# Kernel optimization log

Measured on AMD Instinct MI355X. Metric: run time of the kernel, lower is better.

## Reference

```python
"""One hybrid decoder layer (Hymba-style parallel head groups) with DeepNorm post-normalisation.

Input  x: (BATCH, SEQ, D_MODEL) float32 residual stream.
Output  : (BATCH, SEQ, D_MODEL).

Per layer:
  proj = x @ W_in  (one combined projection; columns split among head groups)
    group A (8 heads): differential attention, partial rotary (first quarter of each sub-head dims)
    group B (8 heads): MoBA block-sparse attention (blocks of 256, top-3 past blocks + own causal block,
                       selected blocks gathered), partial rotary (first quarter of head dims)
  mix = concat(A, B) @ W_out
  x = LayerNorm(alpha * x + mix)
  ffn = W_down( silu(causal_dwconv3(x W_gate)) * (x W_val) )
  x = LayerNorm(alpha * x + ffn)
"""
import math
import jax, jax.numpy as jnp
from jax import lax
import numpy as np

D_MODEL = 2048
BATCH = 4
SEQ = 4096
DEPTH = 1

HEAD_DIM = 128
N_HEADS_TOTAL = D_MODEL // HEAD_DIM
N_DIFF_HEADS = N_HEADS_TOTAL // 2
N_MOBA_HEADS = N_HEADS_TOTAL - N_DIFF_HEADS
DIFF_SUB = HEAD_DIM // 2
DIFF_W = N_DIFF_HEADS * HEAD_DIM
MOBA_W = N_MOBA_HEADS * HEAD_DIM
MIX_W = DIFF_W + MOBA_W
IN_COLS = 3 * DIFF_W + 3 * MOBA_W
ROPE_THETA = 500000.0
ROT_FRACTION = 4
MOBA_BLOCK = 256
MOBA_TOPK = 3
MOBA_Q_CHUNK = 32
DIFF_Q_CHUNK = 128
FFN_DIM = 5632
CONV_W = 3
LN_EPS = 1e-5
RMS_EPS = 1e-5
DEEPNORM_ALPHA = (2.0 * DEPTH) ** 0.25
DEEPNORM_BETA = (8.0 * DEPTH) ** -0.25
DIFF_SCALE = DIFF_SUB ** -0.5
MOBA_SCALE = HEAD_DIM ** -0.5


def rope_tables(seq, rot_dim):
    inv = 1.0 / (ROPE_THETA ** (jnp.arange(0, rot_dim, 2, dtype=jnp.float32) / rot_dim))
    pos = jnp.arange(seq, dtype=jnp.float32)
    ang = pos[:, None] * inv[None, :]
    return jnp.cos(ang), jnp.sin(ang)


def apply_partial_rope(x, cos, sin):
    half = cos.shape[-1]
    rot = 2 * half
    x1, x2, xp = x[..., :half], x[..., half:rot], x[..., rot:]
    c = cos.astype(x.dtype)
    s = sin.astype(x.dtype)
    return jnp.concatenate([x1 * c - x2 * s, x2 * c + x1 * s, xp], axis=-1)


def layer_norm(x, g, b):
    xf = x.astype(jnp.float32)
    mu = jnp.mean(xf, axis=-1, keepdims=True)
    var = jnp.mean(jnp.square(xf - mu), axis=-1, keepdims=True)
    y = (xf - mu) * lax.rsqrt(var + LN_EPS)
    return (y * g.astype(jnp.float32) + b.astype(jnp.float32)).astype(x.dtype)


def diff_attention(q, k, v, lam, lam_init, subln_g, cos, sin):
    B, S = q.shape[0], q.shape[1]
    H = N_DIFF_HEADS
    q = q.reshape(B, S, H, 2, DIFF_SUB).transpose(0, 2, 3, 1, 4)
    k = k.reshape(B, S, H, 2, DIFF_SUB).transpose(0, 2, 3, 1, 4)
    v = v.reshape(B, S, H, HEAD_DIM).transpose(0, 2, 1, 3)
    q = apply_partial_rope(q, cos, sin)
    k = apply_partial_rope(k, cos, sin)
    C = DIFF_Q_CHUNK
    nq = S // C
    q_blocks = jnp.moveaxis(q.reshape(B, H, 2, nq, C, DIFF_SUB), 3, 0)
    kpos = jnp.arange(S)

    def one_block(args):
        q_blk, i = args
        s = jnp.einsum('bhjcd,bhjkd->bhjck', q_blk, k,
                       preferred_element_type=jnp.float32) * DIFF_SCALE
        qpos = i * C + jnp.arange(C)
        s = jnp.where(kpos[None, :] <= qpos[:, None], s, -jnp.inf)
        p = jax.nn.softmax(s, axis=-1)
        a = p[:, :, 0] - lam * p[:, :, 1]
        return jnp.einsum('bhck,bhkd->bhcd', a.astype(v.dtype), v)

    o = lax.map(one_block, (q_blocks, jnp.arange(nq)))
    o = jnp.moveaxis(o, 0, 2).reshape(B, H, S, HEAD_DIM)
    of = o.astype(jnp.float32)
    of = of * lax.rsqrt(jnp.mean(jnp.square(of), axis=-1, keepdims=True) + RMS_EPS)
    of = of * subln_g.astype(jnp.float32) * (1.0 - lam_init)
    return of.astype(v.dtype).transpose(0, 2, 1, 3).reshape(B, S, DIFF_W)


def moba_attention(q, k, v, cos, sin):
    B, S = q.shape[0], q.shape[1]
    H = N_MOBA_HEADS
    q = q.reshape(B, S, H, HEAD_DIM).transpose(0, 2, 1, 3)
    k = k.reshape(B, S, H, HEAD_DIM).transpose(0, 2, 1, 3)
    v = v.reshape(B, S, H, HEAD_DIM).transpose(0, 2, 1, 3)
    q = apply_partial_rope(q, cos, sin)
    k = apply_partial_rope(k, cos, sin)
    NB = -(-S // MOBA_BLOCK)
    S_pad = NB * MOBA_BLOCK
    K_SEL = min(MOBA_TOPK, NB)
    pad = ((0, 0), (0, 0), (0, S_pad - S), (0, 0))
    k_pad = jnp.pad(k, pad)
    v_pad = jnp.pad(v, pad)
    kb = k_pad.reshape(B, H, NB, MOBA_BLOCK, HEAD_DIM)
    vb = v_pad.reshape(B, H, NB, MOBA_BLOCK, HEAD_DIM)
    counts = jnp.minimum(MOBA_BLOCK, S - jnp.arange(NB) * MOBA_BLOCK).astype(jnp.float32)
    kmean = jnp.sum(kb.astype(jnp.float32), axis=3) / counts[None, None, :, None]
    gate = jnp.einsum('bhsd,bhnd->bhsn', q.astype(jnp.float32), kmean)
    qblk = jnp.arange(S) // MOBA_BLOCK
    past = jnp.arange(NB)[None, :] < qblk[:, None]
    gate = jnp.where(past, gate, -jnp.inf)
    top_val, top_idx = lax.top_k(gate, K_SEL)
    top_valid = jnp.isfinite(top_val)

    C = MOBA_Q_CHUNK
    nc = S // C
    q_c = jnp.moveaxis(q.reshape(B, H, nc, C, HEAD_DIM), 2, 0)
    idx_c = jnp.moveaxis(top_idx.reshape(B, H, nc, C, K_SEL), 2, 0)
    val_c = jnp.moveaxis(top_valid.reshape(B, H, nc, C, K_SEL), 2, 0)
    bi = jnp.arange(B)[:, None, None, None]
    hi = jnp.arange(H)[None, :, None, None]

    def one_chunk(args):
        qc, ic, vc, i = args
        start = i * C
        blk_start = (start // MOBA_BLOCK) * MOBA_BLOCK
        k_own = lax.dynamic_slice_in_dim(k_pad, blk_start, MOBA_BLOCK, axis=2)
        v_own = lax.dynamic_slice_in_dim(v_pad, blk_start, MOBA_BLOCK, axis=2)
        qpos = start + jnp.arange(C)
        kpos = blk_start + jnp.arange(MOBA_BLOCK)
        s_own = jnp.einsum('bhcd,bhkd->bhck', qc, k_own,
                           preferred_element_type=jnp.float32) * MOBA_SCALE
        s_own = jnp.where(kpos[None, :] <= qpos[:, None], s_own, -jnp.inf)
        k_sel = kb[bi, hi, ic]
        v_sel = vb[bi, hi, ic]
        s_sel = jnp.einsum('bhcd,bhcjkd->bhcjk', qc, k_sel,
                           preferred_element_type=jnp.float32) * MOBA_SCALE
        s_sel = jnp.where(vc[..., None], s_sel, -jnp.inf)
        s_sel = s_sel.reshape(B, H, C, K_SEL * MOBA_BLOCK)
        p = jax.nn.softmax(jnp.concatenate([s_own, s_sel], axis=-1), axis=-1)
        p_own = p[..., :MOBA_BLOCK].astype(v.dtype)
        p_sel = p[..., MOBA_BLOCK:].reshape(B, H, C, K_SEL, MOBA_BLOCK).astype(v.dtype)
        return (jnp.einsum('bhck,bhkd->bhcd', p_own, v_own)
                + jnp.einsum('bhcjk,bhcjkd->bhcd', p_sel, v_sel))

    o = lax.map(one_chunk, (q_c, idx_c, val_c, jnp.arange(nc)))
    o = jnp.moveaxis(o, 0, 2).reshape(B, H, S, HEAD_DIM)
    return o.transpose(0, 2, 1, 3).reshape(B, S, MOBA_W)


def conv_ffn(h, w_up, conv_w, conv_b, w_down):
    u = h @ w_up
    g, val = u[..., :FFN_DIM], u[..., FFN_DIM:]
    S = h.shape[1]
    gp = jnp.pad(g, ((0, 0), (CONV_W - 1, 0), (0, 0)))
    gc = conv_b + sum(conv_w[j] * gp[:, j:j + S] for j in range(CONV_W))
    return (jax.nn.silu(gc) * val) @ w_down


def setup_inputs(seed: int = 0) -> dict:
    key = jax.random.key(seed)
    ks = jax.random.split(key, 16)
    f32 = jnp.float32
    x = jax.random.normal(ks[0], (BATCH, SEQ, D_MODEL), f32)
    w_in = jax.random.normal(ks[1], (DEPTH, D_MODEL, IN_COLS), f32) * D_MODEL ** -0.5
    col_scale = np.ones((IN_COLS,), np.float32)
    col_scale[2 * DIFF_W:3 * DIFF_W] = DEEPNORM_BETA
    col_scale[3 * DIFF_W + 2 * MOBA_W:] = DEEPNORM_BETA
    w_in = w_in * jnp.asarray(col_scale)
    lambda_q1 = jax.random.normal(ks[2], (DEPTH, DIFF_SUB), f32) * 0.1
    lambda_k1 = jax.random.normal(ks[3], (DEPTH, DIFF_SUB), f32) * 0.1
    lambda_q2 = jax.random.normal(ks[4], (DEPTH, DIFF_SUB), f32) * 0.1
    lambda_k2 = jax.random.normal(ks[5], (DEPTH, DIFF_SUB), f32) * 0.1
    subln_g = 1.0 + 0.02 * jax.random.normal(ks[6], (DEPTH, HEAD_DIM), f32)
    w_out = jax.random.normal(ks[7], (DEPTH, MIX_W, D_MODEL), f32) * (MIX_W ** -0.5 * DEEPNORM_BETA)
    ln1_g = 1.0 + 0.02 * jax.random.normal(ks[8], (DEPTH, D_MODEL), f32)
    ln1_b = 0.02 * jax.random.normal(ks[9], (DEPTH, D_MODEL), f32)
    w_up = jax.random.normal(ks[10], (DEPTH, D_MODEL, 2 * FFN_DIM), f32) * (D_MODEL ** -0.5 * DEEPNORM_BETA)
    conv_w = jax.random.normal(ks[11], (DEPTH, CONV_W, FFN_DIM), f32) * CONV_W ** -0.5
    conv_b = 0.02 * jax.random.normal(ks[12], (DEPTH, FFN_DIM), f32)
    w_down = jax.random.normal(ks[13], (DEPTH, FFN_DIM, D_MODEL), f32) * (FFN_DIM ** -0.5 * DEEPNORM_BETA)
    ln2_g = 1.0 + 0.02 * jax.random.normal(ks[14], (DEPTH, D_MODEL), f32)
    ln2_b = 0.02 * jax.random.normal(ks[15], (DEPTH, D_MODEL), f32)
    return {"x": x, "w_in": w_in, "lambda_q1": lambda_q1, "lambda_k1": lambda_k1,
            "lambda_q2": lambda_q2, "lambda_k2": lambda_k2, "subln_g": subln_g,
            "w_out": w_out, "ln1_g": ln1_g, "ln1_b": ln1_b, "w_up": w_up,
            "conv_w": conv_w, "conv_b": conv_b, "w_down": w_down,
            "ln2_g": ln2_g, "ln2_b": ln2_b}


def reference(x, w_in, lambda_q1, lambda_k1, lambda_q2, lambda_k2, subln_g, w_out,
              ln1_g, ln1_b, w_up, conv_w, conv_b, w_down, ln2_g, ln2_b):
    S = x.shape[1]
    cos_d, sin_d = rope_tables(S, DIFF_SUB // ROT_FRACTION)
    cos_m, sin_m = rope_tables(S, HEAD_DIM // ROT_FRACTION)
    h = x
    for l in range(DEPTH):
        lam_init = 0.8 - 0.6 * math.exp(-0.3 * l)
        lam = (jnp.exp(jnp.sum(lambda_q1[l].astype(jnp.float32) * lambda_k1[l].astype(jnp.float32)))
               - jnp.exp(jnp.sum(lambda_q2[l].astype(jnp.float32) * lambda_k2[l].astype(jnp.float32)))
               + lam_init)
        proj = h @ w_in[l]
        o0 = 0
        q_d = proj[..., o0:o0 + DIFF_W]; o0 += DIFF_W
        k_d = proj[..., o0:o0 + DIFF_W]; o0 += DIFF_W
        v_d = proj[..., o0:o0 + DIFF_W]; o0 += DIFF_W
        q_m = proj[..., o0:o0 + MOBA_W]; o0 += MOBA_W
        k_m = proj[..., o0:o0 + MOBA_W]; o0 += MOBA_W
        v_m = proj[..., o0:o0 + MOBA_W]
        a_out = diff_attention(q_d, k_d, v_d, lam, lam_init, subln_g[l], cos_d, sin_d)
        b_out = moba_attention(q_m, k_m, v_m, cos_m, sin_m)
        mix = jnp.concatenate([a_out, b_out], axis=-1) @ w_out[l]
        h = layer_norm(DEEPNORM_ALPHA * h + mix, ln1_g[l], ln1_b[l])
        f = conv_ffn(h, w_up[l], conv_w[l], conv_b[l], w_down[l])
        h = layer_norm(DEEPNORM_ALPHA * h + f, ln2_g[l], ln2_b[l])
    return h
```

## Files before the change

kernel.hip:

```cpp
#include <hip/hip_runtime.h>
#include <hip/hip_cooperative_groups.h>
#include <cstdio>
#include <cstdint>
#include <cmath>
namespace cg = cooperative_groups;
#ifndef MK_N_LAUNCHES
#define MK_N_LAUNCHES 1
#endif
namespace pg8 {
#define PG8_LAS __attribute__((address_space(3)))
typedef unsigned short bf16_t;
typedef short bf16x8 __attribute__((ext_vector_type(8)));
typedef float f32x4 __attribute__((ext_vector_type(4)));
typedef unsigned u32x4 __attribute__((ext_vector_type(4)));
constexpr int BM = 256, BK = 64, HALF = 128, HTB = HALF * BK * 2  , STAGE_BYTES = 8 * HTB, NXCD = 8, WGM = 8;

__host__ __device__ __forceinline__ int lds_byte(int r, int c) { const int st = (r >> 4) * 2 + (c >> 5), rr = r & 15, cc = c & 31, ob = rr * 64 + cc * 2; return st * 1024 + (ob ^ (((ob >> 9) & 1) << 5)); }
__host__ __device__ __forceinline__ void stage_rc(int b, int& R, int& C) { const int st = b / 1024, sb = b % 1024, swz = sb ^ (((sb >> 9) & 1) << 5); R = (st >> 1) * 16 + swz / 64; C = (st & 1) * 32 + (swz % 64) / 2; }
__host__ __device__ __forceinline__ int perm32(int rho) { const int n = rho >> 4, i = rho & 15; return 8 * (i >> 2) + 4 * n + (i & 3); }

struct Unit { int pm, pn; };
struct Gemm { const bf16_t* A; const bf16_t* Bt; int M, N, K, lda; };

struct StaticOrder {
// ... 214 lines not shown
        for (int t = 0; t < nt; t += 2) {
            const bool last = (t == nt - 2);
            const char* a1 = cA + (size_t)(t + 1) * kstep;
            const char* a2 = last ? nA : cA + (size_t)(t + 2) * kstep; const char* b2 = last ? nB : cB + (size_t)(t + 2) * kstep;
            const char* a3 = a2 + kstep; const char* b3 = b2 + kstep;
            if (last && has_next) S.a_ready(nxt);
            if constexpr (SP2) {
            PG8_LDB(B0, 0, 0); PG8_LDB(B1, 0, 1); PG8_SCHED; PG8_LDA(At, 0, 0); PG8_STAGE(PG8_SA(1, 1), a1 + hstepA, voffA);
            PG8_WAIT_V(8); PG8_WAIT_L(0); PG8_BAR; PG8_MMA(0, 0, At, B0); PG8_MMA(0, 1, At, B1); PG8_BAR; PG8_SCHED;
            PG8_LDA(At, 0, 1); PG8_STAGE(PG8_SB(0, 0), b2, voffB); PG8_STAGE(PG8_SB(0, 1), b2 + hstepB, voffB); PG8_STAGE(PG8_SA(0, 0), a2, voffA);
            PG8_WAIT_V(8); PG8_WAIT_L(0); PG8_BAR; PG8_MMA(1, 0, At, B0); PG8_MMA(1, 1, At, B1); PG8_BAR; PG8_SCHED;
            PG8_LDB(B0, 1, 0); PG8_LDB(B1, 1, 1); PG8_SCHED; PG8_LDA(At, 1, 0); PG8_STAGE(PG8_SA(0, 1), a2 + hstepA, voffA);
            PG8_WAIT_V(8); PG8_WAIT_L(0); PG8_BAR; PG8_MMA(0, 0, At, B0); PG8_MMA(0, 1, At, B1); PG8_BAR; PG8_SCHED;
            PG8_LDA(At, 1, 1); PG8_STAGE(PG8_SB(1, 0), b3, voffB); PG8_STAGE(PG8_SB(1, 1), b3 + hstepB, voffB); PG8_STAGE(PG8_SA(1, 0), a3, voffA);
            PG8_WAIT_V(8); PG8_WAIT_L(0); PG8_BAR; PG8_MMA(1, 0, At, B0); PG8_MMA(1, 1, At, B1); PG8_BAR; PG8_SCHED;
            } else {
            PG8_LDB(B0, 0, 0); PG8_SCHED; PG8_LDA(At, 0, 0); PG8_STAGE(PG8_SA(1, 1), a1 + hstepA, voffA);
            PG8_WAIT_L(8); PG8_BAR; PG8_WAIT_L(0); PG8_MMA(0, 0, At, B0); PG8_BAR; PG8_SCHED;
            PG8_LDB(B1, 0, 1); PG8_STAGE(PG8_SB(0, 0), b2, voffB);
            PG8_BAR; PG8_WAIT_L(0); PG8_MMA(0, 1, At, B1); PG8_BAR;
            PG8_LDA(At, 0, 1); PG8_STAGE(PG8_SA(0, 0), a2, voffA);
            PG8_BAR; PG8_WAIT_L(0); PG8_MMA(1, 0, At, B0); PG8_BAR; PG8_SCHED;
            PG8_STAGE(PG8_SB(0, 1), b2 + hstepB, voffB);
            PG8_WAIT_V(6); PG8_BAR; PG8_MMA(1, 1, At, B1); PG8_BAR;
            PG8_LDB(B0, 1, 0); PG8_SCHED; PG8_LDA(At, 1, 0); PG8_STAGE(PG8_SA(0, 1), a2 + hstepA, voffA);
            PG8_WAIT_L(8); PG8_BAR; PG8_WAIT_L(0); PG8_MMA(0, 0, At, B0); PG8_BAR; PG8_SCHED;
            PG8_LDB(B1, 1, 1); PG8_STAGE(PG8_SB(1, 0), b3, voffB);
            PG8_BAR; PG8_WAIT_L(0); PG8_MMA(0, 1, At, B1); PG8_BAR;
            PG8_LDA(At, 1, 1); PG8_STAGE(PG8_SA(1, 0), a3, voffA);
            PG8_BAR; PG8_WAIT_L(0); PG8_MMA(1, 0, At, B0); PG8_BAR; PG8_SCHED;
            PG8_STAGE(PG8_SB(1, 1), b3 + hstepB, voffB);
            PG8_WAIT_V(6); PG8_BAR; PG8_MMA(1, 1, At, B1); PG8_BAR;
            }
        }
        if constexpr (ALIGN_EPI) { if (wr == 0) PG8_BAR; }
        if constexpr (!Epi::AFTER_DRAIN) { E(acc, cur, wr, wc, fr, fq); S.done(cur); }
        if (!has_next) break;
#pragma unroll
        for (int a = 0; a < 2; ++a)
#pragma unroll
            for (int b = 0; b < 2; ++b)
#pragma unroll
                for (int m = 0; m < 4; ++m)
#pragma unroll
                    for (int n = 0; n < 2; ++n) acc[a][b][m][n] = (f32x4){0.f, 0.f, 0.f, 0.f};
        cur = nxt; cA = nA; cB = nB; ++ui;
        if constexpr (ALIGN_EPI) { if (wr == 1) PG8_BAR; }
    }
    PG8_WAIT_V(0);
    if constexpr (!ALIGN_EPI) { if (wr == 0) PG8_BAR; }
    PG8_BAR;
    if constexpr (Epi::AFTER_DRAIN) { E.fused(acc, cur, wr, wc, fr, fq, lds, wid, lane); S.done(cur); }
#undef PG8_SA
#undef PG8_SB
#undef PG8_STAGE
#undef PG8_LDA
#undef PG8_LDB
#undef PG8_MMA
#undef PG8_WAIT_V
#undef PG8_WAIT_L
#undef PG8_BAR
#undef PG8_SCHED
}
}
namespace att {
#define LAS __attribute__((address_space(3)))
typedef unsigned short bf16_t;
typedef short bf16x8 __attribute__((ext_vector_type(8)));
typedef short s16x4 __attribute__((ext_vector_type(4)));
typedef float f32x4 __attribute__((ext_vector_type(4)));
typedef float f32x16 __attribute__((ext_vector_type(16)));
typedef unsigned u32x4 __attribute__((ext_vector_type(4)));
typedef unsigned u32x2 __attribute__((ext_vector_type(2)));
constexpr int PITCH = 6144;
constexpr int AOP = 2048;
constexpr int OFF_K = 0, OFF_V = 32768, OFF_KM = 65536, OFF_SLOT = 65536 + 8192;
constexpr float NEG = -1.0e30f;
__device__ __forceinline__ int toff(int row, int ch) { return 2048 * (row >> 3) + 512 * (ch >> 2) + 64 * (row & 7) + 16 * ((ch & 3) ^ ((row >> 2) & 3)); }
__device__ __forceinline__ float xsum32(float v) { auto rr = __builtin_amdgcn_permlane32_swap(__float_as_uint(v), __float_as_uint(v), false, false); return __uint_as_float(rr[0]) + __uint_as_float(rr[1]); }
__device__ __forceinline__ float xmax32(float v) { auto rr = __builtin_amdgcn_permlane32_swap(__float_as_uint(v), __float_as_uint(v), false, false); return fmaxf(__uint_as_float(rr[0]), __uint_as_float(rr[1])); }
__device__ __forceinline__ float bf2f(short x) { return __uint_as_float(((unsigned)(unsigned short)x) << 16); }
__device__ __forceinline__ s16x4 vtr(LAS const unsigned char* p) { typedef short v4i16_t __attribute__((ext_vector_type(4))); return __builtin_bit_cast(s16x4, __builtin_amdgcn_ds_read_tr16_b64_v4i16((LAS v4i16_t*)p)); }

struct TileRegs { u32x4 k0, k1, v0, v1; };
__device__ __forceinline__ void tile_load(TileRegs& R, const bf16_t* Kg, const bf16_t* Vg, int tid) {
    const int r0 = tid >> 4, ch = tid & 15;
    R.k0 = *(const u32x4*)(Kg + (size_t)r0 * PITCH + 8 * ch); R.k1 = *(const u32x4*)(Kg + (size_t)(r0 + 32) * PITCH + 8 * ch);
    R.v0 = *(const u32x4*)(Vg + (size_t)r0 * PITCH + 8 * ch); R.v1 = *(const u32x4*)(Vg + (size_t)(r0 + 32) * PITCH + 8 * ch);
}
__device__ __forceinline__ void tile_store(const TileRegs& R, LAS unsigned char* kb, LAS unsigned char* vb, int tid) {
    const int r0 = tid >> 4, ch = tid & 15, o0 = toff(r0, ch);
    *(LAS u32x4*)(kb + o0) = R.k0; *(LAS u32x4*)(kb + o0 + 8192) = R.k1;
    *(LAS u32x4*)(vb + o0) = R.v0; *(LAS u32x4*)(vb + o0 + 8192) = R.v1;
}

template <int NS>
__device__ __forceinline__ void tile_compute(f32x16 (&o)[4], float& m, float& l, const bf16x8 (&qf)[NS], LAS const unsigned char* kb, LAS const unsigned char* vb,
                                             int kch0, int lane, bool causal, int qd, bool lane_sel) {
    const int l32 = lane & 31, hi = lane >> 5;
    const int kx = (l32 >> 2) & 3;
    LAS const unsigned char* kbase0 = kb + 2048 * (l32 >> 3) + 64 * (l32 & 7) + 512 * (kch0 >> 2) + 16 * (hi ^ kx);
    LAS const unsigned char* kbase1 = kb + 2048 * (l32 >> 3) + 64 * (l32 & 7) + 512 * (kch0 >> 2) + 16 * ((2 + hi) ^ kx);
    f32x16 st[2];
#pragma unroll
    for (int b = 0; b < 2; ++b) {
#pragma unroll
        for (int r = 0; r < 16; ++r) st[b][r] = 0.f;
#pragma unroll
        for (int s = 0; s < NS; ++s) {
            const bf16x8 kf = *(LAS const bf16x8*)(((s & 1) ? kbase1 : kbase0) + 8192 * b + 512 * (s >> 1));
            st[b] = __builtin_amdgcn_mfma_f32_32x32x16_bf16(kf, qf[s], st[b], 0, 0, 0);
        }
        __builtin_amdgcn_sched_barrier(0);
    }
    if (causal) {
#pragma unroll
        for (int b = 0; b < 2; ++b)
#pragma unroll
            for (int r = 0; r < 16; ++r) { const int key = 32 * b + (r & 3) + 8 * (r >> 2) + 4 * hi; if (key > qd) st[b][r] = NEG; }
    }
#pragma unroll
    for (int b = 0; b < 2; ++b)
#pragma unroll
        for (int r = 0; r < 16; ++r) st[b][r] = lane_sel ? st[b][r] : NEG;
    float rmax = st[0][0];
#pragma unroll
    for (int b = 0; b < 2; ++b)
#pragma unroll
        for (int r = 0; r < 16; ++r) rmax = fmaxf(rmax, st[b][r]);
    rmax = xmax32(rmax);
    const float mn = fmaxf(m, rmax);
    const float al = __builtin_amdgcn_exp2f(m - mn);
    m = mn;
    float sum = 0.f;
#pragma unroll
    for (int b = 0; b < 2; ++b)
#pragma unroll
        for (int r = 0; r < 16; ++r) { const float p = __builtin_amdgcn_exp2f(st[b][r] - mn); st[b][r] = p; sum += p; }
    l = l * al + sum;
#pragma unroll
    for (int d = 0; d < 4; ++d) o[d] = o[d] * al;
    bf16x8 pf[2][2];
#pragma unroll
    for (int b = 0; b < 2; ++b)
#pragma unroll
        for (int j = 0; j < 2; ++j) { u32x4 w; w.x = pg8::pk_bf16(st[b][8 * j + 0], st[b][8 * j + 1]); w.y = pg8::pk_bf16(st[b][8 * j + 2], st[b][8 * j + 3]);
            w.z = pg8::pk_bf16(st[b][8 * j + 4], st[b][8 * j + 5]); w.w = pg8::pk_bf16(st[b][8 * j + 6], st[b][8 * j + 7]); pf[b][j] = __builtin_bit_cast(bf16x8, w); }
    const int half = (lane >> 4) & 1, qp = (lane & 15) >> 2, p = lane & 3, c3 = 2 * half + (p >> 1);
    LAS const unsigned char* vbase0 = vb + 64 * (4 * hi + qp) + 16 * (c3 ^ hi) + 8 * (p & 1);
    LAS const unsigned char* vbase1 = vb + 64 * (4 * hi + qp) + 16 * (c3 ^ (2 + hi)) + 8 * (p & 1) + 2048;
#pragma unroll
    for (int d = 0; d < 4; ++d) {
        __builtin_amdgcn_sched_barrier(0);
#pragma unroll
        for (int b = 0; b < 2; ++b)
#pragma unroll
            for (int j = 0; j < 2; ++j) {
                const int co = 2048 * (4 * b + 2 * j) + 512 * d;
                const s16x4 lo = vtr(vbase0 + co), hh = vtr(vbase1 + co);
                const bf16x8 vf = {lo[0], lo[1], lo[2], lo[3], hh[0], hh[1], hh[2], hh[3]};
                o[d] = __builtin_amdgcn_mfma_f32_32x32x16_bf16(vf, pf[b][j], o[d], 0, 0, 0);
            }
    }
    __builtin_amdgcn_sched_barrier(0);
}

__device__ __forceinline__ void diff_unit(int b, int h, int i, const bf16_t* P, bf16_t* AO, float lam, const float* subln_g, LAS unsigned char* lds, int tid) {
    const int lane = tid & 63, wid = __builtin_amdgcn_readfirstlane(tid >> 6), w4 = wid >> 1, j = wid & 1, l32 = lane & 31, hi = lane >> 5;
    const size_t rowbase = (size_t)b * 4096; const int q0 = 128 * i + 32 * w4;
    bf16x8 qf[4];
    { const bf16_t* qp = P + (rowbase + q0 + l32) * PITCH + h * 128 + j * 64 + 8 * hi;
#pragma unroll
      for (int s = 0; s < 4; ++s) qf[s] = *(const bf16x8*)(qp + 16 * s); }
    const bf16_t* Kg = P + rowbase * PITCH + 1024 + h * 128; const bf16_t* Vg = P + rowbase * PITCH + 2048 + h * 128;
    f32x16 o[4];
#pragma unroll
    for (int d = 0; d < 4; ++d)
#pragma unroll
        for (int r = 0; r < 16; ++r) o[d][r] = 0.f;
    float m = NEG, l = 0.f;
    const int NT = 2 * (i + 1);
    TileRegs R;
    tile_load(R, Kg, Vg, tid); tile_store(R, lds + OFF_K, lds + OFF_V, tid); __syncthreads();
    for (int t = 0; t < NT; ++t) {
        const int cur = t & 1;
        if (t + 1 < NT) tile_load(R, Kg + (size_t)(t + 1) * 64 * PITCH, Vg + (size_t)(t + 1) * 64 * PITCH, tid);
        const int key0 = 64 * t;
        if (key0 <= q0 + 31) tile_compute<4>(o, m, l, qf, lds + OFF_K + cur * 16384, lds + OFF_V + cur * 16384, 8 * j, lane, key0 + 63 > q0, q0 + l32 - key0, true);
        if (t + 1 < NT) tile_store(R, lds + OFF_K + (cur ^ 1) * 16384, lds + OFF_V + (cur ^ 1) * 16384, tid);
        __syncthreads();
    }
    const float inv = 1.0f / xsum32(l);
#pragma unroll
    for (int d = 0; d < 4; ++d) o[d] = o[d] * inv;
    LAS float* xb = (LAS float*)lds + w4 * 4096;
    if (j == 1) {
#pragma unroll
        for (int d = 0; d < 4; ++d)
#pragma unroll
            for (int r = 0; r < 16; ++r) xb[(d * 16 + r) * 64 + lane] = o[d][r];
    }
    __syncthreads();
    if (j == 0) {
        float ssq = 0.f;
#pragma unroll
        for (int d = 0; d < 4; ++d)
#pragma unroll
            for (int r = 0; r < 16; ++r) { const float v = o[d][r] - lam * xb[(d * 16 + r) * 64 + lane]; o[d][r] = v; ssq += v * v; }
        ssq = xsum32(ssq);
        const float rn = rsqrtf(ssq * (1.0f / 128.0f) + 1e-5f) * 0.8f;
        bf16_t* op = AO + (rowbase + q0 + l32) * AOP + h * 128 + 4 * hi;
#pragma unroll
        for (int d = 0; d < 4; ++d)
#pragma unroll
            for (int g = 0; g < 4; ++g) { const f32x4 gg = *(const f32x4*)(subln_g + 32 * d + 8 * g + 4 * hi);
                u32x2 w; w.x = pg8::pk_bf16(o[d][4 * g] * rn * gg[0], o[d][4 * g + 1] * rn * gg[1]); w.y = pg8::pk_bf16(o[d][4 * g + 2] * rn * gg[2], o[d][4 * g + 3] * rn * gg[3]);
                *(u32x2*)(op + 32 * d + 8 * g) = w; }
    }
    __syncthreads();
}

__device__ __forceinline__ void moba_unit(int b, int h, int blk, const bf16_t* P, bf16_t* AO, const float* kpart, LAS unsigned char* lds, int tid) {
    const int lane = tid & 63, wid = __builtin_amdgcn_readfirstlane(tid >> 6), l32 = lane & 31, hi = lane >> 5;
    const size_t rowbase = (size_t)b * 4096; const int q0 = 256 * blk + 32 * wid;
    bf16x8 qf[8];
    { const bf16_t* qp = P + (rowbase + q0 + l32) * PITCH + 3072 + h * 128 + 8 * hi;
#pragma unroll
      for (int s = 0; s < 8; ++s) qf[s] = *(const bf16x8*)(qp + 16 * s); }
    const bf16_t* Kg = P + rowbase * PITCH + 4096 + h * 128; const bf16_t* Vg = P + rowbase * PITCH + 5120 + h * 128;
    LAS float* km = (LAS float*)(lds + OFF_KM);
    for (int idx = tid; idx < blk * 128; idx += 512) { const int n = idx >> 7, d = idx & 127; const float* kp = kpart + (size_t)((b * 16 + n) * 2) * 1024 + h * 128 + d; km[idx] = kp[0] + kp[1024]; }
    TileRegs R;
    tile_load(R, Kg + (size_t)(256 * blk) * PITCH, Vg + (size_t)(256 * blk) * PITCH, tid); tile_store(R, lds + OFF_K, lds + OFF_V, tid);
    __syncthreads();
    unsigned selmask = 0u;
    {
        float tv0 = -INFINITY, tv1 = -INFINITY, tv2 = -INFINITY; int ti0 = -1, ti1 = -1, ti2 = -1;
        for (int n = 0; n < blk; ++n) {
            float part = 0.f;
#pragma unroll
            for (int s = 0; s < 8; ++s) { const LAS float* kp = km + n * 128 + 16 * s + 8 * hi; const f32x4 ka = *(const LAS f32x4*)kp, kc = *(const LAS f32x4*)(kp + 4);
                part += bf2f(qf[s][0]) * ka[0] + bf2f(qf[s][1]) * ka[1] + bf2f(qf[s][2]) * ka[2] + bf2f(qf[s][3]) * ka[3] + bf2f(qf[s][4]) * kc[0] + bf2f(qf[s][5]) * kc[1] + bf2f(qf[s][6]) * kc[2] + bf2f(qf[s][7]) * kc[3]; }
            const float tot = xsum32(part);
            if (tot > tv0) { tv2 = tv1; ti2 = ti1; tv1 = tv0; ti1 = ti0; tv0 = tot; ti0 = n; }
            else if (tot > tv1) { tv2 = tv1; ti2 = ti1; tv1 = tot; ti1 = n; }
            else if (tot > tv2) { tv2 = tot; ti2 = n; }
        }
        if (ti0 >= 0) selmask |= 1u << ti0; if (ti1 >= 0) selmask |= 1u << ti1; if (ti2 >= 0) selmask |= 1u << ti2;
    }
    f32x16 o[4];
#pragma unroll
    for (int d = 0; d < 4; ++d)
#pragma unroll
        for (int r = 0; r < 16; ++r) o[d][r] = 0.f;
    float m = NEG, l = 0.f;
    const int NT = 4 + 4 * blk;
    for (int t = 0; t < NT; ++t) {
        const int cur = t & 1;
        if (t + 1 < NT) { const int t1 = t + 1; const int key0n = (t1 < 4) ? 256 * blk + 64 * t1 : 64 * (t1 - 4); tile_load(R, Kg + (size_t)key0n * PITCH, Vg + (size_t)key0n * PITCH, tid); }
        bool doit, causal, sel; int qd;
        if (t < 4) { const int kr = 64 * t, qr0 = 32 * wid; doit = kr <= qr0 + 31; causal = kr + 63 > qr0; qd = qr0 + l32 - kr; sel = true; }
        else { const int n = (t - 4) >> 2; sel = (selmask >> n) & 1u; doit = __any(sel); causal = false; qd = 0; }
        if (doit) tile_compute<8>(o, m, l, qf, lds + OFF_K + cur * 16384, lds + OFF_V + cur * 16384, 0, lane, causal, qd, sel);
        if (t + 1 < NT) tile_store(R, lds + OFF_K + (cur ^ 1) * 16384, lds + OFF_V + (cur ^ 1) * 16384, tid);
        __syncthreads();
    }
    const float inv = 1.0f / xsum32(l);
    bf16_t* op = AO + (rowbase + q0 + l32) * AOP + 1024 + h * 128 + 4 * hi;
#pragma unroll
    for (int d = 0; d < 4; ++d)
#pragma unroll
        for (int g = 0; g < 4; ++g) { u32x2 w; w.x = pg8::pk_bf16(o[d][4 * g] * inv, o[d][4 * g + 1] * inv); w.y = pg8::pk_bf16(o[d][4 * g + 2] * inv, o[d][4 * g + 3] * inv); *(u32x2*)(op + 32 * d + 8 * g) = w; }
}
}
#define LAS __attribute__((address_space(3)))
typedef unsigned short bf16;
typedef unsigned v4u __attribute__((ext_vector_type(4)));
typedef unsigned v2u __attribute__((ext_vector_type(2)));
typedef float f32x4 __attribute__((ext_vector_type(4)));
#ifndef ATT_REPS
#define ATT_REPS 1
#endif
#ifndef SKIPMASK
#define SKIPMASK 0
#endif
constexpr int NWAVES = 8;
constexpr int N_LAUNCHES = MK_N_LAUNCHES;
constexpr int NPH = 9;
constexpr int SEQ = 4096, NB = 4, M = NB * SEQ, D = 2048, NPROJ = 6144, FF = 5632, NUP = 2 * FF;
constexpr float LN_EPS = 1e-5f;
constexpr float ALPHA = 1.189207115002721f;
constexpr float LOG2E = 1.4426950408889634f;
constexpr size_t MiB = 1u << 20;
constexpr size_t WS_CTL = 0;
constexpr size_t WS_TABD = 1 * MiB, WS_TABM = WS_TABD + 4096 * 16 * 4;
constexpr size_t WS_KPART = 2 * MiB;
constexpr size_t WS_WUP = 4 * MiB, WS_WDOWN = 48 * MiB, WS_WIN = 72 * MiB, WS_WOUT = 96 * MiB;
constexpr size_t WS_XB = 104 * MiB, WS_P = 168 * MiB, WS_AO = 360 * MiB;
constexpr size_t WS_ACT = 168 * MiB;
constexpr size_t WS_HG = 424 * MiB, WS_FX = 428 * MiB;
constexpr size_t WS_H1B = 448 * MiB, WS_END = 512 * MiB;
static_assert(WS_ACT + (size_t)M * FF * 2 <= WS_AO && WS_FX + (size_t)64 * 4 * FF * 4 <= WS_H1B && WS_AO + (size_t)M * D * 2 <= WS_H1B && WS_WIN + (size_t)NPROJ * D * 2 <= WS_WOUT && WS_WDOWN + (size_t)D * FF * 2 <= WS_WIN, "ws map");
constexpr int LDS_BYTES = 147456;
constexpr int LDS_MISC = 131072;

struct Args { const float* in[16]; float* out; unsigned char* ws; float invD[8]; float invM[16]; int ph_lo, ph_hi; };

__device__ __forceinline__ float wave_sum(float v) {
#pragma unroll
    for (int o = 1; o < 64; o <<= 1) v += __shfl_xor(v, o);
    return v;
}
template <int UPMAP> __device__ __forceinline__ void p0_transpose_item(const float* W, int K, int N, bf16* WT, LAS float* scr, int item, int lane) {
    const int nblk = N / 32, kb = item / nblk, nb = item % nblk, k0 = 64 * kb, n0 = 32 * nb;
    const int r0 = UPMAP ? ((n0 < 5632) ? 256 * (n0 >> 7) + (n0 & 127) : 256 * ((n0 - 5632) >> 7) + 128 + ((n0 - 5632) & 127)) : n0;
#pragma unroll 8
    for (int i = 0; i < 32; ++i) { const int kk = 2 * i + (lane >> 5); scr[kk * 33 + (lane & 31)] = W[(size_t)(k0 + kk) * N + n0 + (lane & 31)]; }
    asm volatile("s_waitcnt lgkmcnt(0)" ::: "memory");
    const int c = lane & 7;
#pragma unroll
    for (int j = 0; j < 4; ++j) { const int n = (lane >> 3) + 8 * j; const LAS float* s = scr + (8 * c) * 33 + n;
        v4u o; o.x = pg8::pk_bf16(s[0 * 33], s[1 * 33]); o.y = pg8::pk_bf16(s[2 * 33], s[3 * 33]); o.z = pg8::pk_bf16(s[4 * 33], s[5 * 33]); o.w = pg8::pk_bf16(s[6 * 33], s[7 * 33]);
        *(v4u*)(WT + (size_t)(r0 + n) * K + k0 + 8 * c) = o; }
    asm volatile("s_waitcnt lgkmcnt(0)" ::: "memory");
}
__device__ __forceinline__ void ln_rows(float* io, bf16* ob, const float* g, const float* bta, int gw, int NGW, int lane) {
    for (int m = gw; m < M; m += NGW) {
        f32x4* xr = (f32x4*)(io + (size_t)m * D) + lane;
        f32x4 v[8]; float s = 0.f;
#pragma unroll
        for (int j = 0; j < 8; ++j) { v[j] = xr[64 * j]; s += (v[j].x + v[j].y) + (v[j].z + v[j].w); }
        const float mean = wave_sum(s) * (1.f / D); float s2 = 0.f;
#pragma unroll
        for (int j = 0; j < 8; ++j) { v[j] = v[j] - mean; s2 += (v[j].x * v[j].x + v[j].y * v[j].y) + (v[j].z * v[j].z + v[j].w * v[j].w); }
        const float rstd = rsqrtf(wave_sum(s2) * (1.f / D) + LN_EPS);
#pragma unroll
        for (int j = 0; j < 8; ++j) { const f32x4 gg = *((const f32x4*)g + lane + 64 * j), bb = *((const f32x4*)bta + lane + 64 * j);
            const f32x4 y = v[j] * rstd * gg + bb; xr[64 * j] = y;
            if (ob) { v2u w; w.x = pg8::pk_bf16(y.x, y.y); w.y = pg8::pk_bf16(y.z, y.w); *((v2u*)(ob + (size_t)m * D) + lane + 64 * j) = w; } }
    }
}

__global__ void __launch_bounds__(NWAVES * 64, 2) mega(Args args) {
    extern __shared__ __attribute__((aligned(16))) unsigned char lds_raw[];
    LAS unsigned char* lds = (LAS unsigned char*)lds_raw;
    cg::grid_group grid = cg::this_grid();
    const int G = gridDim.x, bx = blockIdx.x;
#define TIDS() int tid = threadIdx.x; asm volatile("" : "+v"(tid)); const int lane = tid & 63, wave = __builtin_amdgcn_readfirstlane(tid >> 6); const int gw = bx * NWAVES + wave, NGW = G * NWAVES; (void)lane; (void)gw; (void)NGW
    const int lo = args.ph_lo, hi = args.ph_hi;
#define IN(k) (lo <= (k) && (k) < hi)
#define SEAM(k) do { if (IN(k) && IN((k) + 1)) grid.sync(); } while (0)

    if (IN(0) && !(SKIPMASK & (1 << 0))) { TIDS();
        const float* x = args.in[0]; const float* w_in = args.in[1]; const float* w_out = args.in[7]; const float* w_up = args.in[10]; const float* w_down = args.in[13]; unsigned char* ws = args.ws; unsigned* ctl = (unsigned*)(ws + WS_CTL); float* tabD = (float*)(ws + WS_TABD); float* tabM = (float*)(ws + WS_TABM); bf16* Wt_in = (bf16*)(ws + WS_WIN); bf16* Wt_out = (bf16*)(ws + WS_WOUT); bf16* Wt_up = (bf16*)(ws + WS_WUP); bf16* Wt_down = (bf16*)(ws + WS_WDOWN); bf16* XB = (bf16*)(ws + WS_XB);

        if (bx == 0 && tid == 0) { ctl[0] = 0u; ctl[64] = 0u; }
        LAS float* scr = (LAS float*)(lds + wave * 16384);
        constexpr int I_IN = (D / 64) * (NPROJ / 32), I_OUT = (D / 64) * (D / 32), I_UP = (D / 64) * (NUP / 32), I_DN = (FF / 64) * (D / 32);
        constexpr int NITEMS = I_IN + I_OUT + I_UP + I_DN;
        for (int it = gw; it < NITEMS; it += NGW) {
            int r = it;
            if (r < I_IN) { p0_transpose_item<0>(w_in, D, NPROJ, Wt_in, scr, r, lane); continue; } r -= I_IN;
            if (r < I_OUT) { p0_transpose_item<0>(w_out, D, D, Wt_out, scr, r, lane); continue; } r -= I_OUT;
            if (r < I_UP) { p0_transpose_item<1>(w_up, D, NUP, Wt_up, scr, r, lane); continue; } r -= I_UP;
            p0_transpose_item<0>(w_down, FF, D, Wt_down, scr, r, lane);
        }
        const int gt = bx * (NWAVES * 64) + tid, NGT = G * NWAVES * 64;
        for (size_t i = gt; i < (size_t)M * D / 8; i += NGT) { const f32x4 a = ((const f32x4*)x)[2 * i], b = ((const f32x4*)x)[2 * i + 1];
            v4u o; o.x = pg8::pk_bf16(a.x, a.y); o.y = pg8::pk_bf16(a.z, a.w); o.z = pg8::pk_bf16(b.x, b.y); o.w = pg8::pk_bf16(b.z, b.w); ((v4u*)XB)[i] = o; }
        for (int i = gt; i < SEQ * 24; i += NGT) { const int pos = i / 24, k = i % 24;
            if (k < 8) { const float ang = (float)pos * args.invD[k]; tabD[pos * 16 + k] = cosf(ang); tabD[pos * 16 + 8 + k] = sinf(ang); }
            else { const int kk = k - 8; const float ang = (float)pos * args.invM[kk]; tabM[pos * 32 + kk] = cosf(ang); tabM[pos * 32 + 16 + kk] = sinf(ang); } }
    }
    SEAM(0);
    if (IN(1) && !(SKIPMASK & (1 << 1))) { TIDS();
        unsigned char* ws = args.ws; float* tabD = (float*)(ws + WS_TABD); float* tabM = (float*)(ws + WS_TABM); float* kpart = (float*)(ws + WS_KPART); bf16* Wt_in = (bf16*)(ws + WS_WIN); bf16* XB = (bf16*)(ws + WS_XB); bf16* P = (bf16*)(ws + WS_P);

        pg8::Gemm g{XB, Wt_in, M, NPROJ, D, D}; pg8::StaticOrder S; S.init(M, NPROJ, G, bx);
        pg8::EpiProj E{P, tabD, tabM, kpart, 0.125f * LOG2E, 0.08838834764831845f * LOG2E};
        pg8::gemm_phase<pg8::EpiProj, pg8::StaticOrder, true, true>(lds, g, S, E);
    }
    SEAM(1);
    if (IN(2) && !(SKIPMASK & (1 << 2))) { TIDS();
        const float* lq1 = args.in[2]; const float* lk1 = args.in[3]; const float* lq2 = args.in[4]; const float* lk2 = args.in[5]; const float* subln_g = args.in[6]; unsigned char* ws = args.ws; unsigned* ctl = (unsigned*)(ws + WS_CTL); float* kpart = (float*)(ws + WS_KPART); bf16* P = (bf16*)(ws + WS_P); bf16* AO = (bf16*)(ws + WS_AO);

        float lam;
        { const float a = wave_sum(lq1[lane] * lk1[lane]), b = wave_sum(lq2[lane] * lk2[lane]); lam = expf(a) - expf(b) + 0.2f; }
        volatile LAS int* slot = (volatile LAS int*)(lds + att::OFF_SLOT);
        for (int rep = 0; rep < ATT_REPS; ++rep)
        for (;;) {
            __syncthreads();
            if (tid == 0) *slot = (int)atomicAdd(ctl + 64 * rep, 1u);
            __syncthreads();
            const int idx = *slot;
            if (idx >= 1536) break;
            const int gq = 15 - idx / 96, rem = idx % 96, type = rem >> 5, bh = rem & 31, b = bh >> 3, h = bh & 7;
            if (type == 0) {
#ifndef NO_MOBA
 att::moba_unit(b, h, gq, P, AO, kpart, lds, tid);
#endif
 }
            else
#ifndef NO_DIFF
 att::diff_unit(b, h, type == 1 ? 2 * gq + 1 : 2 * gq, P, AO, lam, subln_g, lds, tid);
#else
 ;
#endif
        }
    }
    SEAM(2);
    if (IN(3) && !(SKIPMASK & (1 << 3))) { TIDS();
        const float* x = args.in[0]; float* out = args.out; unsigned char* ws = args.ws; bf16* AO = (bf16*)(ws + WS_AO); bf16* Wt_out = (bf16*)(ws + WS_WOUT);

        pg8::Gemm g{AO, Wt_out, M, D, D, D}; pg8::StaticOrder S; S.init(M, D, G, bx);
        pg8::EpiResid E{x, out, D, ALPHA};
        pg8::gemm_phase<pg8::EpiResid, pg8::StaticOrder, true, true>(lds, g, S, E);
    }
    SEAM(3);
    if (IN(4) && !(SKIPMASK & (1 << 4))) { TIDS(); const float* ln1_g = args.in[8]; const float* ln1_b = args.in[9]; float* out = args.out; unsigned char* ws = args.ws; bf16* H1B = (bf16*)(ws + WS_H1B); ln_rows(out, H1B, ln1_g, ln1_b, gw, NGW, lane); }
    SEAM(4);
    if (IN(5) && !(SKIPMASK & (1 << 5))) { TIDS();
        const float* conv_w = args.in[11]; const float* conv_b = args.in[12]; unsigned char* ws = args.ws;
        pg8::Gemm g{(bf16*)(ws + WS_H1B), (bf16*)(ws + WS_WUP), M, NUP, D, D}; pg8::StaticOrder S; S.init(M, NUP, G, bx);
        pg8::EpiConvGate E{(bf16*)(ws + WS_ACT), conv_w, conv_b, (float*)(ws + WS_HG), (float*)(ws + WS_FX), (LAS float*)(lds + LDS_MISC)};
        pg8::gemm_phase<pg8::EpiConvGate, pg8::StaticOrder, true, true>(lds, g, S, E);
    }
    SEAM(5);
    if (IN(7) && !(SKIPMASK & (1 << 7))) { TIDS();
        const float* conv_w = args.in[11]; float* out = args.out; unsigned char* ws = args.ws;
        bf16* ACT = (bf16*)(ws + WS_ACT); const float* HG = (const float*)(ws + WS_HG); const float* FX = (const float*)(ws + WS_FX);
        pg8::StaticOrder S; S.init(M, D, G, bx);
        { pg8::Unit u; int last = -1;
          for (int i = 0; S.next(i, u); ++i) { const int pm = u.pm; if ((pm & 15) == 0 || pm == last) continue; last = pm;
            for (int idx = tid; idx < 2 * (FF / 4); idx += NWAVES * 64) { const int r = idx / (FF / 4), f = 4 * (idx % (FF / 4));
                const f32x4 gp = *(const f32x4*)(FX + (((size_t)pm * 2 + r) * 2) * FF + f), vv = *(const f32x4*)(FX + (((size_t)pm * 2 + r) * 2 + 1) * FF + f);
                const f32x4 h1 = *(const f32x4*)(HG + ((size_t)(pm - 1) * 2 + 1) * FF + f), h2 = *(const f32x4*)(HG + ((size_t)(pm - 1) * 2) * FF + f);
                const f32x4 w0 = *(const f32x4*)(conv_w + f), w1 = *(const f32x4*)(conv_w + FF + f);
                const f32x4 gc = (r == 0) ? gp + w1 * h1 + w0 * h2 : gp + w0 * h1;
                f32x4 a;
#pragma unroll
                for (int e = 0; e < 4; ++e) a[e] = vv[e] * gc[e] * __builtin_amdgcn_rcpf(1.f + __builtin_amdgcn_exp2f(-1.4426950408889634f * gc[e]));
                v2u w; w.x = pg8::pk_bf16(a[0], a[1]); w.y = pg8::pk_bf16(a[2], a[3]);
                *(v2u*)(ACT + (size_t)(pm * 256 + r) * FF + f) = w; } }
          __threadfence(); __syncthreads(); }
        pg8::Gemm g{ACT, (bf16*)(ws + WS_WDOWN), M, D, FF, FF};
        pg8::EpiResid E{out, out, D, ALPHA};
        pg8::gemm_phase<pg8::EpiResid, pg8::StaticOrder, true, true>(lds, g, S, E);
    }
    SEAM(7);
    if (IN(8) && !(SKIPMASK & (1 << 8))) { TIDS(); const float* ln2_g = args.in[14]; const float* ln2_b = args.in[15]; float* out = args.out; ln_rows(out, nullptr, ln2_g, ln2_b, gw, NGW, lane); }
#undef IN
#undef SEAM
}

extern "C" void kernel_launch(void* const* d_in, const int* in_sizes, int n_in, void* d_out, int out_size, void* d_ws, size_t ws_size, hipStream_t stream) {
    static int grid = 0;
    if (grid == 0) {
        if (n_in != 16 || in_sizes[0] != M * D || out_size != M * D || ws_size < WS_END) { fprintf(stderr, "kernel_launch: unexpected shapes (n_in %d, in0 %d, out %d, ws %zu); nothing launched\n", n_in, n_in > 0 ? in_sizes[0] : -1, out_size, ws_size); grid = -1; return; }
        int dev = 0, cus = 0, per_cu = 0;
        if (hipGetDevice(&dev) != hipSuccess || hipDeviceGetAttribute(&cus, hipDeviceAttributeMultiprocessorCount, dev) != hipSuccess) { grid = -1; return; }
        if (hipFuncSetAttribute((const void*)mega, hipFuncAttributeMaxDynamicSharedMemorySize, LDS_BYTES) != hipSuccess) { fprintf(stderr, "kernel_launch: hipFuncSetAttribute failed\n"); grid = -1; return; }
        if (hipOccupancyMaxActiveBlocksPerMultiprocessor(&per_cu, (const void*)mega, NWAVES * 64, LDS_BYTES) != hipSuccess || per_cu < 1) { fprintf(stderr, "kernel_launch: occupancy query failed (%d)\n", per_cu); (void)hipGetLastError(); per_cu = 1; }
        grid = cus * per_cu;
    }
    if (grid < 0) return;
    Args a{};
    for (int i = 0; i < 16; ++i) a.in[i] = (const float*)d_in[i];
    a.out = (float*)d_out; a.ws = (unsigned char*)d_ws;
    for (int i = 0; i < 8; ++i) a.invD[i] = (float)(1.0 / pow(500000.0, (double)(2 * i) / 16.0));
    for (int i = 0; i < 16; ++i) a.invM[i] = (float)(1.0 / pow(500000.0, (double)(2 * i) / 32.0));
    if (N_LAUNCHES == 1) {
        a.ph_lo = 0; a.ph_hi = NPH;
        void* kargs[] = {&a};
        hipError_t e = hipLaunchCooperativeKernel((const void*)mega, dim3(grid), dim3(NWAVES * 64), kargs, LDS_BYTES, stream);
        if (e != hipSuccess) fprintf(stderr, "cooperative launch failed: %s (grid %d)\n", hipGetErrorString(e), grid);
    } else {
        for (int ph = 0; ph < NPH; ++ph) { a.ph_lo = ph; a.ph_hi = ph + 1; hipLaunchKernelGGL(mega, dim3(grid), dim3(NWAVES * 64), LDS_BYTES, stream, a); }
    }
}
```

Baseline: 2.317 ms.

## Use direct global-to-LDS loads and lazy-rescale softmax in attention tiles

Replaces the register-staged K/V tile load and store with global_load_lds DMA into the double buffer, removing the separate register round-trip and store step. Rewrites the online softmax so the running max is folded into the MFMA accumulator init (negm) and rescaling happens only when some score exceeds a threshold, skipping the per-tile max subtraction and o rescale in the common case. Also makes the lane-select masking compile-time for diff heads and adds REP_P* macros, defaulting to 1, that repeat phases for timing. The threshold-based rescale lets exp2 inputs grow as large as 2^8 before rescaling, which carries some precision and overflow risk.

```diff
diff --git a/kernel.hip b/kernel.hip
--- a/kernel.hip
+++ b/kernel.hip
@@ -320,21 +320,24 @@
 __device__ __forceinline__ float bf2f(short x) { return __uint_as_float(((unsigned)(unsigned short)x) << 16); }
 __device__ __forceinline__ s16x4 vtr(LAS const unsigned char* p) { typedef short v4i16_t __attribute__((ext_vector_type(4))); return __builtin_bit_cast(s16x4, __builtin_amdgcn_ds_read_tr16_b64_v4i16((LAS v4i16_t*)p)); }
 
-struct TileRegs { u32x4 k0, k1, v0, v1; };
-__device__ __forceinline__ void tile_load(TileRegs& R, const bf16_t* Kg, const bf16_t* Vg, int tid) {
-    const int r0 = tid >> 4, ch = tid & 15;
-    R.k0 = *(const u32x4*)(Kg + (size_t)r0 * PITCH + 8 * ch); R.k1 = *(const u32x4*)(Kg + (size_t)(r0 + 32) * PITCH + 8 * ch);
-    R.v0 = *(const u32x4*)(Vg + (size_t)r0 * PITCH + 8 * ch); R.v1 = *(const u32x4*)(Vg + (size_t)(r0 + 32) * PITCH + 8 * ch);
-}
-__device__ __forceinline__ void tile_store(const TileRegs& R, LAS unsigned char* kb, LAS unsigned char* vb, int tid) {
-    const int r0 = tid >> 4, ch = tid & 15, o0 = toff(r0, ch);
-    *(LAS u32x4*)(kb + o0) = R.k0; *(LAS u32x4*)(kb + o0 + 8192) = R.k1;
-    *(LAS u32x4*)(vb + o0) = R.v0; *(LAS u32x4*)(vb + o0 + 8192) = R.v1;
-}
-
-template <int NS>
-__device__ __forceinline__ void tile_compute(f32x16 (&o)[4], float& m, float& l, const bf16x8 (&qf)[NS], LAS const unsigned char* kb, LAS const unsigned char* vb,
-                                             int kch0, int lane, bool causal, int qd, bool lane_sel) {
+struct TileSrc { int off; };
+__device__ __forceinline__ TileSrc tile_src(int wid, int lane) {
+    const int row = 8 * (wid >> 1) + ((lane & 31) >> 2);
+    const int ch = 8 * (wid & 1) + 4 * (lane >> 5) + ((lane & 3) ^ ((row >> 2) & 3));
+    TileSrc t; t.off = row * PITCH + 8 * ch; return t;
+}
+__device__ __forceinline__ void tile_dma(const TileSrc& ts, const bf16_t* Kg, const bf16_t* Vg, LAS unsigned char* kb, LAS unsigned char* vb, int wid) {
+    __builtin_amdgcn_global_load_lds((const unsigned*)(Kg + ts.off), (LAS unsigned*)(kb + wid * 1024), 16, 0, 0);
+    __builtin_amdgcn_global_load_lds((const unsigned*)(Kg + ts.off + 32 * PITCH), (LAS unsigned*)(kb + wid * 1024 + 8192), 16, 0, 0);
+    __builtin_amdgcn_global_load_lds((const unsigned*)(Vg + ts.off), (LAS unsigned*)(vb + wid * 1024), 16, 0, 0);
+    __builtin_amdgcn_global_load_lds((const unsigned*)(Vg + ts.off + 32 * PITCH), (LAS unsigned*)(vb + wid * 1024 + 8192), 16, 0, 0);
+}
+
+constexpr float THR = 8.0f;
+#define MAX3(a, b, c) __builtin_fmaxf(__builtin_fmaxf((a), (b)), (c))
+template <int NS, bool SEL>
+__device__ __forceinline__ void tile_compute(f32x16 (&o)[4], f32x16& negm, float& mu, float& l, const bf16x8 (&qf)[NS], LAS const unsigned char* kb, LAS const unsigned char* vb,
+                                             int kch0, int lane, bool causal, int qd, bool lane_sel, bool first) {
     const int l32 = lane & 31, hi = lane >> 5;
     const int kx = (l32 >> 2) & 3;
     LAS const unsigned char* kbase0 = kb + 2048 * (l32 >> 3) + 64 * (l32 & 7) + 512 * (kch0 >> 2) + 16 * (hi ^ kx);
@@ -343,11 +346,9 @@
 #pragma unroll
     for (int b = 0; b < 2; ++b) {
 #pragma unroll
-        for (int r = 0; r < 16; ++r) st[b][r] = 0.f;
-#pragma unroll
         for (int s = 0; s < NS; ++s) {
             const bf16x8 kf = *(LAS const bf16x8*)(((s & 1) ? kbase1 : kbase0) + 8192 * b + 512 * (s >> 1));
-            st[b] = __builtin_amdgcn_mfma_f32_32x32x16_bf16(kf, qf[s], st[b], 0, 0, 0);
+            st[b] = __builtin_amdgcn_mfma_f32_32x32x16_bf16(kf, qf[s], s == 0 ? negm : st[b], 0, 0, 0);
         }
         __builtin_amdgcn_sched_barrier(0);
     }
@@ -357,27 +358,36 @@
 #pragma unroll
             for (int r = 0; r < 16; ++r) { const int key = 32 * b + (r & 3) + 8 * (r >> 2) + 4 * hi; if (key > qd) st[b][r] = NEG; }
     }
+    if (SEL) {
+#pragma unroll
+        for (int b = 0; b < 2; ++b)
+#pragma unroll
+            for (int r = 0; r < 16; ++r) st[b][r] = lane_sel ? st[b][r] : NEG;
+    }
+    float ra = MAX3(st[0][0], st[0][1], st[1][0]), rb = MAX3(st[0][2], st[0][3], st[1][1]);
+    ra = MAX3(ra, st[1][2], st[1][3]);
+#pragma unroll
+    for (int r = 4; r < 16; r += 4) { ra = MAX3(ra, st[0][r], st[0][r + 1]); rb = MAX3(rb, st[0][r + 2], st[0][r + 3]); ra = MAX3(ra, st[1][r], st[1][r + 1]); rb = MAX3(rb, st[1][r + 2], st[1][r + 3]); }
+    const float rm = xmax32(fmaxf(ra, rb));
+    if (first || __any(rm > THR)) {
+        const float dl = first ? rm : fmaxf(rm, 0.f);
+        mu += dl;
+#pragma unroll
+        for (int b = 0; b < 2; ++b)
+#pragma unroll
+            for (int r = 0; r < 16; ++r) st[b][r] -= dl;
+#pragma unroll
+        for (int r = 0; r < 16; ++r) negm[r] = -mu;
+        if (!first) { const float f = __builtin_amdgcn_exp2f(-dl); l *= f;
+#pragma unroll
+            for (int d = 0; d < 4; ++d) o[d] = o[d] * f; }
+    }
+    float sum = 0.f;
 #pragma unroll
     for (int b = 0; b < 2; ++b)
 #pragma unroll
-        for (int r = 0; r < 16; ++r) st[b][r] = lane_sel ? st[b][r] : NEG;
-    float rmax = st[0][0];
-#pragma unroll
-    for (int b = 0; b < 2; ++b)
-#pragma unroll
-        for (int r = 0; r < 16; ++r) rmax = fmaxf(rmax, st[b][r]);
-    rmax = xmax32(rmax);
-    const float mn = fmaxf(m, rmax);
-    const float al = __builtin_amdgcn_exp2f(m - mn);
-    m = mn;
-    float sum = 0.f;
-#pragma unroll
-    for (int b = 0; b < 2; ++b)
-#pragma unroll
-        for (int r = 0; r < 16; ++r) { const float p = __builtin_amdgcn_exp2f(st[b][r] - mn); st[b][r] = p; sum += p; }
-    l = l * al + sum;
-#pragma unroll
-    for (int d = 0; d < 4; ++d) o[d] = o[d] * al;
+        for (int r = 0; r < 16; ++r) { const float p = __builtin_amdgcn_exp2f(st[b][r]); st[b][r] = p; sum += p; }
+    l += sum;
     bf16x8 pf[2][2];
 #pragma unroll
     for (int b = 0; b < 2; ++b)
@@ -416,16 +426,17 @@
     for (int d = 0; d < 4; ++d)
 #pragma unroll
         for (int r = 0; r < 16; ++r) o[d][r] = 0.f;
-    float m = NEG, l = 0.f;
+    float mu = 0.f, l = 0.f; f32x16 negm;
+#pragma unroll
+    for (int r = 0; r < 16; ++r) negm[r] = 0.f;
     const int NT = 2 * (i + 1);
-    TileRegs R;
-    tile_load(R, Kg, Vg, tid); tile_store(R, lds + OFF_K, lds + OFF_V, tid); __syncthreads();
+    const TileSrc ts = tile_src(wid, lane);
+    tile_dma(ts, Kg, Vg, lds + OFF_K, lds + OFF_V, wid); __syncthreads();
     for (int t = 0; t < NT; ++t) {
         const int cur = t & 1;
-        if (t + 1 < NT) tile_load(R, Kg + (size_t)(t + 1) * 64 * PITCH, Vg + (size_t)(t + 1) * 64 * PITCH, tid);
+        if (t + 1 < NT) tile_dma(ts, Kg + (size_t)(t + 1) * 64 * PITCH, Vg + (size_t)(t + 1) * 64 * PITCH, lds + OFF_K + (cur ^ 1) * 16384, lds + OFF_V + (cur ^ 1) * 16384, wid);
         const int key0 = 64 * t;
-        if (key0 <= q0 + 31) tile_compute<4>(o, m, l, qf, lds + OFF_K + cur * 16384, lds + OFF_V + cur * 16384, 8 * j, lane, key0 + 63 > q0, q0 + l32 - key0, true);
-        if (t + 1 < NT) tile_store(R, lds + OFF_K + (cur ^ 1) * 16384, lds + OFF_V + (cur ^ 1) * 16384, tid);
+        if (key0 <= q0 + 31) tile_compute<4, false>(o, negm, mu, l, qf, lds + OFF_K + cur * 16384, lds + OFF_V + cur * 16384, 8 * j, lane, key0 + 63 > q0, q0 + l32 - key0, true, t == 0);
         __syncthreads();
     }
     const float inv = 1.0f / xsum32(l);
@@ -468,8 +479,8 @@
     const bf16_t* Kg = P + rowbase * PITCH + 4096 + h * 128; const bf16_t* Vg = P + rowbase * PITCH + 5120 + h * 128;
     LAS float* km = (LAS float*)(lds + OFF_KM);
     for (int idx = tid; idx < blk * 128; idx += 512) { const int n = idx >> 7, d = idx & 127; const float* kp = kpart + (size_t)((b * 16 + n) * 2) * 1024 + h * 128 + d; km[idx] = kp[0] + kp[1024]; }
-    TileRegs R;
-    tile_load(R, Kg + (size_t)(256 * blk) * PITCH, Vg + (size_t)(256 * blk) * PITCH, tid); tile_store(R, lds + OFF_K, lds + OFF_V, tid);
+    const TileSrc ts = tile_src(wid, lane);
+    tile_dma(ts, Kg + (size_t)(256 * blk) * PITCH, Vg + (size_t)(256 * blk) * PITCH, lds + OFF_K, lds + OFF_V, wid);
     __syncthreads();
     unsigned selmask = 0u;
     {
@@ -491,16 +502,18 @@
     for (int d = 0; d < 4; ++d)
 #pragma unroll
         for (int r = 0; r < 16; ++r) o[d][r] = 0.f;
-    float m = NEG, l = 0.f;
+    float mu = 0.f, l = 0.f; f32x16 negm;
+#pragma unroll
+    for (int r = 0; r < 16; ++r) negm[r] = 0.f;
     const int NT = 4 + 4 * blk;
     for (int t = 0; t < NT; ++t) {
         const int cur = t & 1;
-        if (t + 1 < NT) { const int t1 = t + 1; const int key0n = (t1 < 4) ? 256 * blk + 64 * t1 : 64 * (t1 - 4); tile_load(R, Kg + (size_t)key0n * PITCH, Vg + (size_t)key0n * PITCH, tid); }
+        if (t + 1 < NT) { const int t1 = t + 1; const int key0n = (t1 < 4) ? 256 * blk + 64 * t1 : 64 * (t1 - 4);
+            tile_dma(ts, Kg + (size_t)key0n * PITCH, Vg + (size_t)key0n * PITCH, lds + OFF_K + (cur ^ 1) * 16384, lds + OFF_V + (cur ^ 1) * 16384, wid); }
         bool doit, causal, sel; int qd;
         if (t < 4) { const int kr = 64 * t, qr0 = 32 * wid; doit = kr <= qr0 + 31; causal = kr + 63 > qr0; qd = qr0 + l32 - kr; sel = true; }
         else { const int n = (t - 4) >> 2; sel = (selmask >> n) & 1u; doit = __any(sel); causal = false; qd = 0; }
-        if (doit) tile_compute<8>(o, m, l, qf, lds + OFF_K + cur * 16384, lds + OFF_V + cur * 16384, 0, lane, causal, qd, sel);
-        if (t + 1 < NT) tile_store(R, lds + OFF_K + (cur ^ 1) * 16384, lds + OFF_V + (cur ^ 1) * 16384, tid);
+        if (doit) tile_compute<8, true>(o, negm, mu, l, qf, lds + OFF_K + cur * 16384, lds + OFF_V + cur * 16384, 0, lane, causal, qd, sel, t == 0);
         __syncthreads();
     }
     const float inv = 1.0f / xsum32(l);
@@ -516,6 +529,18 @@
 typedef unsigned v4u __attribute__((ext_vector_type(4)));
 typedef unsigned v2u __attribute__((ext_vector_type(2)));
 typedef float f32x4 __attribute__((ext_vector_type(4)));
+#ifndef REP_P0
+#define REP_P0 1
+#endif
+#ifndef REP_P1
+#define REP_P1 1
+#endif
+#ifndef REP_P3
+#define REP_P3 1
+#endif
+#ifndef REP_P5
+#define REP_P5 1
+#endif
 #ifndef ATT_REPS
 #define ATT_REPS 1
 #endif
@@ -589,7 +614,7 @@
 #define IN(k) (lo <= (k) && (k) < hi)
 #define SEAM(k) do { if (IN(k) && IN((k) + 1)) grid.sync(); } while (0)
 
-    if (IN(0) && !(SKIPMASK & (1 << 0))) { TIDS();
+    if (IN(0) && !(SKIPMASK & (1 << 0))) for (int rep_ = 0; rep_ < REP_P0; ++rep_) { if (rep_) grid.sync(); TIDS();
         const float* x = args.in[0]; const float* w_in = args.in[1]; const float* w_out = args.in[7]; const float* w_up = args.in[10]; const float* w_down = args.in[13]; unsigned char* ws = args.ws; unsigned* ctl = (unsigned*)(ws + WS_CTL); float* tabD = (float*)(ws + WS_TABD); float* tabM = (float*)(ws + WS_TABM); bf16* Wt_in = (bf16*)(ws + WS_WIN); bf16* Wt_out = (bf16*)(ws + WS_WOUT); bf16* Wt_up = (bf16*)(ws + WS_WUP); bf16* Wt_down = (bf16*)(ws + WS_WDOWN); bf16* XB = (bf16*)(ws + WS_XB);
 
         if (bx == 0 && tid == 0) { ctl[0] = 0u; ctl[64] = 0u; }
@@ -611,7 +636,7 @@
             else { const int kk = k - 8; const float ang = (float)pos * args.invM[kk]; tabM[pos * 32 + kk] = cosf(ang); tabM[pos * 32 + 16 + kk] = sinf(ang); } }
     }
     SEAM(0);
-    if (IN(1) && !(SKIPMASK & (1 << 1))) { TIDS();
+    if (IN(1) && !(SKIPMASK & (1 << 1))) for (int rep_ = 0; rep_ < REP_P1; ++rep_) { if (rep_) grid.sync(); TIDS();
         unsigned char* ws = args.ws; float* tabD = (float*)(ws + WS_TABD); float* tabM = (float*)(ws + WS_TABM); float* kpart = (float*)(ws + WS_KPART); bf16* Wt_in = (bf16*)(ws + WS_WIN); bf16* XB = (bf16*)(ws + WS_XB); bf16* P = (bf16*)(ws + WS_P);
 
         pg8::Gemm g{XB, Wt_in, M, NPROJ, D, D}; pg8::StaticOrder S; S.init(M, NPROJ, G, bx);
@@ -647,7 +672,7 @@
         }
     }
     SEAM(2);
-    if (IN(3) && !(SKIPMASK & (1 << 3))) { TIDS();
+    if (IN(3) && !(SKIPMASK & (1 << 3))) for (int rep_ = 0; rep_ < REP_P3; ++rep_) { if (rep_) grid.sync(); TIDS();
         const float* x = args.in[0]; float* out = args.out; unsigned char* ws = args.ws; bf16* AO = (bf16*)(ws + WS_AO); bf16* Wt_out = (bf16*)(ws + WS_WOUT);
 
         pg8::Gemm g{AO, Wt_out, M, D, D, D}; pg8::StaticOrder S; S.init(M, D, G, bx);
@@ -657,7 +682,7 @@
     SEAM(3);
     if (IN(4) && !(SKIPMASK & (1 << 4))) { TIDS(); const float* ln1_g = args.in[8]; const float* ln1_b = args.in[9]; float* out = args.out; unsigned char* ws = args.ws; bf16* H1B = (bf16*)(ws + WS_H1B); ln_rows(out, H1B, ln1_g, ln1_b, gw, NGW, lane); }
     SEAM(4);
-    if (IN(5) && !(SKIPMASK & (1 << 5))) { TIDS();
+    if (IN(5) && !(SKIPMASK & (1 << 5))) for (int rep_ = 0; rep_ < REP_P5; ++rep_) { if (rep_) grid.sync(); TIDS();
         const float* conv_w = args.in[11]; const float* conv_b = args.in[12]; unsigned char* ws = args.ws;
         pg8::Gemm g{(bf16*)(ws + WS_H1B), (bf16*)(ws + WS_WUP), M, NUP, D, D}; pg8::StaticOrder S; S.init(M, NUP, G, bx);
         pg8::EpiConvGate E{(bf16*)(ws + WS_ACT), conv_w, conv_b, (float*)(ws + WS_HG), (float*)(ws + WS_FX), (LAS float*)(lds + LDS_MISC)};
```

Result: faster. 2.222 ms (-4.1%).
